# Optimization experiments

Hardware: AMD Instinct MI355X
Metric: run time of the kernel (lower is better)

Reference implementation:

```python
import math
import jax
import jax.numpy as jnp
from jax import lax

D_MODEL = 1024
BATCH = 32
SEQ = 256
DEPTH = 2
DEC_BATCH = 8
DEC_SEQ = 1024
PAST_LEN = 256

GRID_W = 64
ROPE_BASE = 10000.0
RMS_EPS = 1e-6
Q_BLOCK = 128

H_A = 8
QK_NOPE = 64
QK_ROPE = 32
V_HD_A = 64
Q_LORA = 256
KV_LORA = 128
H_B = 4
DIFF_HD = 64
DIFF_VD = 2 * DIFF_HD
H_C = 8
DK_C = 64
DV_C = D_MODEL // H_C
MLSTM_CHUNK = 64
I_BIAS_INIT = -2.0
F_BIAS_INIT = 3.0
D_FF = -(-8 * D_MODEL // (3 * 256)) * 256

IN_AB = Q_LORA + KV_LORA + QK_ROPE + 3 * H_B * 2 * DIFF_HD
OUT_AB = H_A * V_HD_A + H_B * DIFF_VD
IN_C = 2 * H_C * DK_C + 2 * H_C * DV_C + 4 * H_C
N_EVEN = (DEPTH + 1) // 2
N_ODD = DEPTH // 2


def rms_norm(x, g):
    xf = x.astype(jnp.float32)
    y = xf * lax.rsqrt(jnp.mean(xf * xf, axis=-1, keepdims=True) + RMS_EPS)
    return (y * g.astype(jnp.float32)).astype(x.dtype)


def rope1d(x, pos):
    half = x.shape[-1] // 2
    freqs = jnp.power(ROPE_BASE, -jnp.arange(half, dtype=jnp.float32) / half)
    ang = pos[:, None] * freqs[None, :]
    cos = jnp.cos(ang).astype(x.dtype)
    sin = jnp.sin(ang).astype(x.dtype)
    x1, x2 = x[..., :half], x[..., half:]
    return jnp.concatenate([x1 * cos - x2 * sin, x1 * sin + x2 * cos], axis=-1)


def rope2d(x, rows, cols):
    h = x.shape[-1] // 2
    return jnp.concatenate([rope1d(x[..., :h], rows), rope1d(x[..., h:], cols)], axis=-1)


def rope2d_pair(x, rows, cols):
    return jnp.concatenate([rope2d(x[..., :DIFF_HD], rows, cols), rope2d(x[..., DIFF_HD:], rows, cols)], axis=-1)


def grid_positions(n_tok):
    n_rows = n_tok // GRID_W
    t = jnp.arange(n_rows * GRID_W)
    return (t // GRID_W).astype(jnp.float32), (t % GRID_W).astype(jnp.float32)


def softmax_probs(q, k, scale):
    s = jnp.einsum('bhqd,bhkd->bhqk', q, k).astype(jnp.float32) * scale
    return jax.nn.softmax(s, axis=-1)


def map_query_blocks(fn, *qs):
    B, H, T, _ = qs[0].shape
    nb = T // Q_BLOCK
    blocks = tuple(q.reshape(B, H, nb, Q_BLOCK, q.shape[-1]).transpose(2, 0, 1, 3, 4) for q in qs)
    out = lax.map(lambda qb: fn(*qb), blocks)
    return out.transpose(1, 2, 0, 3, 4).reshape(B, H, T, out.shape[-1])


def adaln(cond, w, b):
    return jnp.split((jax.nn.silu(cond) @ w + b)[:, None, :], 6, axis=-1)


def modulate(x, g, shift, scale):
    return rms_norm(x, g) * (1.0 + scale) + shift


def swiglu(h, w_in, w_out):
    a, b = jnp.split(h @ w_in, 2, axis=-1)
    return (jax.nn.silu(a) * b) @ w_out


def even_mixer(h, w_in, g_ql, g_kvl, w_uq, w_ukv, lam_vec, g_sub, w_out, lam_init, pos=None, ctx=None):
    B, T, _ = h.shape
    c0 = Q_LORA
    c1 = c0 + KV_LORA
    c2 = c1 + QK_ROPE
    c3 = c2 + H_B * 2 * DIFF_HD
    c4 = c3 + H_B * 2 * DIFF_HD
    cq, ckv, kr, dq, dk, dv = jnp.split(h @ w_in, [c0, c1, c2, c3, c4], axis=-1)
    ckv = rms_norm(ckv, g_kvl)
    qa = (rms_norm(cq, g_ql) @ w_uq).reshape(B, T, H_A, QK_NOPE + QK_ROPE).transpose(0, 2, 1, 3)
    q_nope, q_rope = qa[..., :QK_NOPE], qa[..., QK_NOPE:]
    dq = dq.reshape(B, T, H_B, 2 * DIFF_HD).transpose(0, 2, 1, 3)
    dk = dk.reshape(B, T, H_B, 2 * DIFF_HD).transpose(0, 2, 1, 3)
    dv = dv.reshape(B, T, H_B, DIFF_VD).transpose(0, 2, 1, 3)
    own = (ckv, kr, dk, dv)
    if pos is None:
        ckv_all, kr_all, dk_all, dv_all = own
    else:
        rows, cols = pos
        q_rope = rope2d(q_rope, rows, cols)
        dq = rope2d_pair(dq, rows, cols)
        ckv_c, kr_c, dk_c, dv_c = ctx
        ckv_all = jnp.concatenate([ckv, ckv_c], axis=1)
        kr_all = jnp.concatenate([rope2d(kr, rows, cols), kr_c], axis=1)
        dk_all = jnp.concatenate([rope2d_pair(dk, rows, cols), dk_c], axis=2)
        dv_all = jnp.concatenate([dv, dv_c], axis=2)
    K = ckv_all.shape[1]
    kv = (ckv_all @ w_ukv).reshape(B, K, H_A, QK_NOPE + V_HD_A).transpose(0, 2, 1, 3)
    k_a = jnp.concatenate([kv[..., :QK_NOPE], jnp.broadcast_to(kr_all[:, None], (B, H_A, K, QK_ROPE))], axis=-1)
    v_a = kv[..., QK_NOPE:]
    q_a = jnp.concatenate([q_nope, q_rope], axis=-1)
    scale_a = (QK_NOPE + QK_ROPE) ** -0.5

    def mla_block(qb):
        p = softmax_probs(qb, k_a, scale_a)
        return jnp.einsum('bhqk,bhkd->bhqd', p.astype(v_a.dtype), v_a)

    out_a = map_query_blocks(mla_block, q_a)
    lv = lam_vec.astype(jnp.float32)
    lam = jnp.exp(jnp.sum(lv[0] * lv[1])) - jnp.exp(jnp.sum(lv[2] * lv[3])) + lam_init
    k1, k2 = dk_all[..., :DIFF_HD], dk_all[..., DIFF_HD:]
    scale_b = DIFF_HD ** -0.5

    def diff_block(q1, q2):
        p = softmax_probs(q1, k1, scale_b) - lam * softmax_probs(q2, k2, scale_b)
        return jnp.einsum('bhqk,bhkd->bhqd', p.astype(dv_all.dtype), dv_all)

    out_b = map_query_blocks(diff_block, dq[..., :DIFF_HD], dq[..., DIFF_HD:])
    out_b = rms_norm(out_b, g_sub) * (1.0 - lam_init)
    merged = jnp.concatenate([out_a.transpose(0, 2, 1, 3).reshape(B, T, H_A * V_HD_A),
                              out_b.transpose(0, 2, 1, 3).reshape(B, T, H_B * DIFF_VD)], axis=-1)
    return merged @ w_out, own


def mlstm_chunked(q, k, v, li, lf, C0, n0, m0):
    B, H, T, dk = q.shape
    dv = v.shape[-1]
    L = MLSTM_CHUNK
    nc = T // L
    f32 = jnp.float32
    qc = q.astype(f32).reshape(B, H, nc, L, dk)
    kc = k.astype(f32).reshape(B, H, nc, L, dk)
    vc = v.astype(f32).reshape(B, H, nc, L, dv)
    lic = li.reshape(B, H, nc, L)
    b = jnp.cumsum(lf.reshape(B, H, nc, L), axis=-1)
    g = b[..., -1]
    a = g[..., None] - b + lic
    a_max = jnp.max(a, axis=-1)
    w = jnp.exp(a - a_max[..., None])
    kv_chunk = jnp.einsum('bhcl,bhcld,bhcle->bhcde', w, kc, vc)
    kn_chunk = jnp.einsum('bhcl,bhcld->bhcd', w, kc)

    def step(carry, inp):
        C, n, m = carry
        g_j, am_j, kv_j, kn_j = inp
        m_new = jnp.maximum(g_j + m, am_j)
        s_old = jnp.exp(g_j + m - m_new)
        s_new = jnp.exp(am_j - m_new)
        C_new = s_old[..., None, None] * C + s_new[..., None, None] * kv_j
        n_new = s_old[..., None] * n + s_new[..., None] * kn_j
        return (C_new, n_new, m_new), (C, n, m)

    xs = (jnp.moveaxis(g, 2, 0), jnp.moveaxis(a_max, 2, 0), jnp.moveaxis(kv_chunk, 2, 0), jnp.moveaxis(kn_chunk, 2, 0))
    init = (C0.astype(f32), n0.astype(f32), m0.astype(f32))
    (Cf, nf, mf), (Cp, np_, mp) = lax.scan(step, init, xs)
    Cp = jnp.moveaxis(Cp, 0, 2)
    np_ = jnp.moveaxis(np_, 0, 2)
    mp = jnp.moveaxis(mp, 0, 2)
    mask = jnp.tril(jnp.ones((L, L), dtype=bool))
    dlog = jnp.where(mask, b[..., :, None] - b[..., None, :] + lic[..., None, :], -jnp.inf)
    m_inter = b + mp[..., None]
    m_t = jnp.maximum(m_inter, jnp.max(dlog, axis=-1))
    s = jnp.einsum('bhcld,bhcsd->bhcls', qc, kc) * jnp.exp(dlog - m_t[..., None])
    inter = jnp.exp(m_inter - m_t)
    num = jnp.einsum('bhcls,bhcse->bhcle', s, vc) + inter[..., None] * jnp.einsum('bhcld,bhcde->bhcle', qc, Cp)
    den = jnp.sum(s, axis=-1) + inter * jnp.einsum('bhcld,bhcd->bhcl', qc, np_)
    h = num / jnp.maximum(jnp.abs(den), jnp.exp(-m_t))[..., None]
    return h.reshape(B, H, T, dv), Cf, nf, mf


def odd_mixer(h, w_in, b_gate, g_norm, w_out, C0, n0, m0):
    B, T, _ = h.shape
    s0 = H_C * DK_C
    q, k, v, o, gates = jnp.split(h @ w_in, [s0, 2 * s0, 2 * s0 + H_C * DV_C, 2 * s0 + 2 * H_C * DV_C], axis=-1)

    def heads(x, d):
        return x.reshape(B, T, H_C, d).transpose(0, 2, 1, 3)

    q = heads(q, DK_C)
    k = heads(k, DK_C) * (DK_C ** -0.5)
    v = heads(v, DV_C)
    gts = (gates.astype(jnp.float32) + b_gate.astype(jnp.float32)).reshape(B, T, 4, H_C).transpose(2, 0, 3, 1)
    li_f, lf_f = gts[0], jax.nn.log_sigmoid(gts[1])
    li_b, lf_b = gts[2], jax.nn.log_sigmoid(gts[3])
    h_f, Cf, nf, mf = mlstm_chunked(q, k, v, li_f, lf_f, C0[:, 0], n0[:, 0], m0[:, 0])

    def flip(x):
        return jnp.flip(x, axis=2)

    h_b, Cb, nb, mb = mlstm_chunked(flip(q), flip(k), flip(v), flip(li_b), flip(lf_b), C0[:, 1], n0[:, 1], m0[:, 1])
    hs = rms_norm(h_f + flip(h_b), g_norm).transpose(0, 2, 1, 3).reshape(B, T, H_C * DV_C)
    y = (hs.astype(h.dtype) * jax.nn.sigmoid(o)) @ w_out
    return y, (jnp.stack([Cf, Cb], axis=1), jnp.stack([nf, nb], axis=1), jnp.stack([mf, mb], axis=1))


def setup_inputs(seed: int = 0) -> dict:
    key = jax.random.key(seed)
    ks = iter(jax.random.split(key, 40))

    def nrm(shape, scale=1.0):
        return scale * jax.random.normal(next(ks), shape, jnp.float32)

    def gain(shape):
        return 1.0 + nrm(shape, 0.05)

    gate_offsets = jnp.repeat(jnp.array([I_BIAS_INIT, F_BIAS_INIT, I_BIAS_INIT, F_BIAS_INIT], jnp.float32), H_C)
    return {
        'x_prompt': nrm((BATCH, SEQ, D_MODEL)),
        'x_sample': nrm((DEC_BATCH, DEC_SEQ, D_MODEL)),
        'cache_mla_ckv': nrm((DEC_BATCH, N_EVEN, PAST_LEN, KV_LORA)),
        'cache_mla_krope': nrm((DEC_BATCH, N_EVEN, PAST_LEN, QK_ROPE)),
        'cache_diff_k': nrm((DEC_BATCH, N_EVEN, H_B, PAST_LEN, 2 * DIFF_HD)),
        'cache_diff_v': nrm((DEC_BATCH, N_EVEN, H_B, PAST_LEN, DIFF_VD)),
        'state_mlstm_C': nrm((DEC_BATCH, N_ODD, 2, H_C, DK_C, DV_C), 0.3),
        'state_mlstm_n': nrm((DEC_BATCH, N_ODD, 2, H_C, DK_C), 0.3),
        'state_mlstm_m': nrm((DEC_BATCH, N_ODD, 2, H_C)),
        'c': nrm((DEC_BATCH, D_MODEL)),
        'c_ctx': nrm((D_MODEL,)),
        'w_ada': nrm((DEPTH, D_MODEL, 6 * D_MODEL), 0.5 * D_MODEL ** -0.5),
        'b_ada': nrm((DEPTH, 6 * D_MODEL), 0.1),
        'g_mix': gain((DEPTH, D_MODEL)),
        'g_ffn': gain((DEPTH, D_MODEL)),
        'w_ffn_in': nrm((DEPTH, D_MODEL, 2 * D_FF), D_MODEL ** -0.5),
        'w_ffn_out': nrm((DEPTH, D_FF, D_MODEL), D_FF ** -0.5),
        'w_in_ab': nrm((N_EVEN, D_MODEL, IN_AB), D_MODEL ** -0.5),
# ... rest of the reference not shown
```

## Files before the change

kernel.hip:

```cpp
#include <hip/hip_runtime.h>
#include <hip/hip_cooperative_groups.h>
#include <cstdio>
#include <cstdint>
namespace cg = cooperative_groups;
__device__ __forceinline__ int ltid() { int t = threadIdx.x; asm volatile("" : "+v"(t)); return t; }
__device__ __forceinline__ int lbid() { int b = blockIdx.x; asm volatile("" : "+s"(b)); return b; }
#define MK_COOP 1
namespace pg8 {
#define PG8_LAS __attribute__((address_space(3)))
typedef unsigned short bf16_t;
typedef short bf16x8 __attribute__((ext_vector_type(8)));
typedef float f32x4 __attribute__((ext_vector_type(4)));
typedef unsigned u32x4 __attribute__((ext_vector_type(4)));
constexpr int BM = 256, BK = 64, HALF = 128, HTB = HALF * BK * 2  , STAGE_BYTES = 8 * HTB, NXCD = 8, WGM = 8;

__host__ __device__ __forceinline__ int lds_byte(int r, int c) { const int st = (r >> 4) * 2 + (c >> 5), rr = r & 15, cc = c & 31, ob = rr * 64 + cc * 2; return st * 1024 + (ob ^ (((ob >> 9) & 1) << 5)); }
__host__ __device__ __forceinline__ void stage_rc(int b, int& R, int& C) { const int st = b / 1024, sb = b % 1024, swz = sb ^ (((sb >> 9) & 1) << 5); R = (st >> 1) * 16 + swz / 64; C = (st & 1) * 32 + (swz % 64) / 2; }
__host__ __device__ __forceinline__ int perm32(int rho) { const int n = rho >> 4, i = rho & 15; return 8 * (i >> 2) + 4 * n + (i & 3); }

struct Unit { int pm, pn; };
struct Gemm { const bf16_t* A; const bf16_t* Bt; int M, N, K; };

struct StaticOrder {
    int nM, nN, nwg, G, c;
// ... 665 lines not shown
        for (int g = 0; g < 4; ++g) {
            const f32x4 gv = *(const f32x4*)(gs + dvt * 32 + g * 8 + 4 * hi);
            u32x2 w; w.x = pk2(o[dvt][4 * g] * rstd * gv.x, o[dvt][4 * g + 1] * rstd * gv.y); w.y = pk2(o[dvt][4 * g + 2] * rstd * gv.z, o[dvt][4 * g + 3] * rstd * gv.w);
            *(u32x2*)(op + dvt * 32 + g * 8) = w;
        }
}

__device__ __forceinline__ void phase_attn(const Args& a, LAS unsigned char* lds) {
    const int lane = ltid() & 63, G = gridDim.x;
    const float* lv = a.in[22];
    const float lam = expf(wave_sum(lv[lane] * lv[64 + lane])) - expf(wave_sum(lv[128 + lane] * lv[192 + lane])) + 0.2f;
    for (int Lx = lbid(); Lx < 1024; Lx += G) {
        const int s = Lx >> 8, i = Lx & 255;
        if (i < 128) {
            if (s == 0) attn_diff_unit(a, lds, true, i >> 4, (i >> 2) & 3, i & 3, lam);
            else if (s == 1) attn_mla_unit(a, lds, false, i >> 3, i & 7, 0);
        } else {
            const int j = i - 128;
            if (s < 2) { const int u = 2 * j + s; attn_mla_unit(a, lds, true, u >> 5, (u >> 2) & 7, u & 3); }
            else if (s == 2) attn_mla_unit(a, lds, false, i >> 3, i & 7, 0);
            else attn_diff_unit(a, lds, false, j >> 2, j & 3, 0, lam);
        }
    }
}

__device__ __forceinline__ void scan_unit(const Args& a, LAS unsigned char* lds, bool isS, int b, int h, int dir) {
    unsigned char* ws = a.ws;
    const int tid = ltid(), lane = tid & 63, wave = tid >> 6, r32 = lane & 31, hi = lane >> 5;
    const bf16* Y2 = (const bf16*)(ws + WS_Y);
    bf16* CP = (bf16*)(a.out + OUT_Y); float* NP = (float*)(ws + WS_NP); float* MP = (float*)(ws + WS_MP);
    const float* bg = a.in[26];
    const int T = isS ? 1024 : 256, nc = isS ? 16 : 4, tok0 = isS ? NPROMPT + b * 1024 : b * 256;
    const int cpbase = isS ? 2048 + ((b * 8 + h) * 2 + dir) * 16 : ((b * 8 + h) * 2 + dir) * 4;
    LAS bf16* kT = (LAS bf16*)lds; LAS bf16* vT = kT + 64 * 72; LAS float* sW = (LAS float*)(vT + 128 * 72); LAS float* sSc = sW + 64;
    const int dt = wave & 1, et = wave >> 1;
    f32x16 C; float nst = 0.f, mst = 0.f;
#pragma unroll
    for (int r = 0; r < 16; ++r) C[r] = 0.f;
    if (isS) {
        const size_t sb = (size_t)((b * 2 + dir) * 8 + h);
        const float* C0 = a.in[6] + sb * 8192;
#pragma unroll
        for (int r = 0; r < 16; ++r) C[r] = C0[(size_t)(32 * dt + (r & 3) + 8 * (r >> 2) + 4 * hi) * 128 + 32 * et + r32];
        nst = a.in[7][sb * 64 + lane]; mst = a.in[8][sb];
    }
    const float bgi = bg[(2 * dir) * 8 + h], bgf = bg[(2 * dir + 1) * 8 + h];
    for (int c = 0; c < nc; ++c) {
        if (wave == 0) {
            const int tok = tok0 + (dir ? T - 1 - (64 * c + lane) : 64 * c + lane);
            const bf16* yr = Y2 + (size_t)tok * 3328 + 3072;
            const float gi = bf2f(yr[(2 * dir) * 8 + h]) + bgi, gf = bf2f(yr[(2 * dir + 1) * 8 + h]) + bgf;
            const float lf = log_sigmoid(gf);
            const float bc = scan_sum(lf, lane); const float g = __shfl(bc, 63);
            const float aa = g - bc + gi; const float amax = wave_max(aa);
            sW[lane] = expf(aa - amax) * 0.125f;
            if (lane == 0) { sSc[0] = g; sSc[1] = amax; }
        }
        __syncthreads();
        const float g = sSc[0], amax = sSc[1];
        {
            const int j = tid >> 3, dc = tid & 7; const int tok = tok0 + (dir ? T - 1 - (64 * c + j) : 64 * c + j);
            const u32x4 kw = *(const u32x4*)(Y2 + (size_t)tok * 3328 + 512 + h * 64 + dc * 8); const float wj = sW[j];
            LAS bf16* kp = kT + (dc * 8) * 72 + j;
            kp[0] = (bf16)f2bf(bflo(kw.x) * wj); kp[72] = (bf16)f2bf(bfhi(kw.x) * wj); kp[144] = (bf16)f2bf(bflo(kw.y) * wj); kp[216] = (bf16)f2bf(bfhi(kw.y) * wj);
            kp[288] = (bf16)f2bf(bflo(kw.z) * wj); kp[360] = (bf16)f2bf(bfhi(kw.z) * wj); kp[432] = (bf16)f2bf(bflo(kw.w) * wj); kp[504] = (bf16)f2bf(bfhi(kw.w) * wj);
#pragma unroll
            for (int q = 0; q < 2; ++q) {
                const int p = tid + q * 512, jv = p >> 4, cc = p & 15; const int tokv = tok0 + (dir ? T - 1 - (64 * c + jv) : 64 * c + jv);
                const u32x4 vw = *(const u32x4*)(Y2 + (size_t)tokv * 3328 + 1024 + h * 128 + cc * 8);
                LAS bf16* vp = vT + (cc * 8) * 72 + jv;
                vp[0] = (bf16)(vw.x & 0xffffu); vp[72] = (bf16)(vw.x >> 16); vp[144] = (bf16)(vw.y & 0xffffu); vp[216] = (bf16)(vw.y >> 16);
                vp[288] = (bf16)(vw.z & 0xffffu); vp[360] = (bf16)(vw.z >> 16); vp[432] = (bf16)(vw.w & 0xffffu); vp[504] = (bf16)(vw.w >> 16);
            }
        }
        __syncthreads();
        f32x16 kv;
#pragma unroll
        for (int r = 0; r < 16; ++r) kv[r] = 0.f;
#pragma unroll
        for (int lc = 0; lc < 4; ++lc) {
            const bf16x8 A = *(const LAS bf16x8*)(kT + (32 * dt + r32) * 72 + 16 * lc + 8 * hi);
            const bf16x8 B = *(const LAS bf16x8*)(vT + (32 * et + r32) * 72 + 16 * lc + 8 * hi);
            kv = mfma32(A, B, kv);
        }
        float kn = 0.f;
        if (wave == 0) {
#pragma unroll
            for (int q = 0; q < 8; ++q) { const u32x4 w = *(const LAS u32x4*)(kT + lane * 72 + q * 8);
                kn += (bflo(w.x) + bfhi(w.x)) + (bflo(w.y) + bfhi(w.y)) + (bflo(w.z) + bfhi(w.z)) + (bflo(w.w) + bfhi(w.w)); }
        }
        const int cpi = cpbase + c;
        bf16* cp = CP + (size_t)cpi * 8192 + (size_t)(32 * et + r32) * 64 + 32 * dt + 4 * hi;
#pragma unroll
        for (int g4 = 0; g4 < 4; ++g4) { u32x2 w; w.x = pk2(C[4 * g4], C[4 * g4 + 1]); w.y = pk2(C[4 * g4 + 2], C[4 * g4 + 3]); *(u32x2*)(cp + 8 * g4) = w; }
        if (wave == 0) { NP[(size_t)cpi * 64 + lane] = nst; if (lane == 0) MP[cpi] = mst; }
        const float mnew = fmaxf(g + mst, amax); const float so = expf(g + mst - mnew), sn = expf(amax - mnew);
#pragma unroll
        for (int r = 0; r < 16; ++r) C[r] = so * C[r] + sn * kv[r];
        nst = so * nst + sn * kn; mst = mnew;
        __syncthreads();
    }
    if (!isS) {
        const size_t sb = (size_t)((b * 2 + dir) * 8 + h);
        float* Co = a.out + OUT_C + sb * 8192;
#pragma unroll
        for (int r = 0; r < 16; ++r) Co[(size_t)(32 * dt + (r & 3) + 8 * (r >> 2) + 4 * hi) * 128 + 32 * et + r32] = C[r];
        if (wave == 0) { a.out[OUT_N + sb * 64 + lane] = nst; if (lane == 0) a.out[OUT_M + sb] = mst; }
    }
}
__device__ __forceinline__ void phase_scan(const Args& a, LAS unsigned char* lds) {
    const int G = gridDim.x;
    for (int Lx = lbid(); Lx < 1024; Lx += G) {
        const int s = Lx >> 8, i = Lx & 255;
        if (i < 128) { if (s == 0) scan_unit(a, lds, true, i >> 4, (i >> 1) & 7, i & 1); }
        else { const int v = (i - 128) * 4 + s; scan_unit(a, lds, false, v >> 4, (v >> 1) & 7, v & 1); }
    }
}

__device__ __forceinline__ void intra_unit(const Args& a, LAS unsigned char* lds, bool isS, int b, int h, int c) {
    unsigned char* ws = a.ws;
    const int tid = ltid(), lane = tid & 63, wave = tid >> 6, r32 = lane & 31, hi = lane >> 5;
    const bf16* Y2 = (const bf16*)(ws + WS_Y);
    const bf16* CP = (const bf16*)(a.out + OUT_Y); const float* NP = (const float*)(ws + WS_NP); const float* MP = (const float*)(ws + WS_MP);
    bf16* HS = (bf16*)(ws + WS_HS);
    const float* bg = a.in[26];
    const int nc = isS ? 16 : 4, tok0 = (isS ? NPROMPT + b * 1024 : b * 256) + 64 * c;
    const int cpb = isS ? 2048 + ((b * 8 + h) * 2) * 16 : ((b * 8 + h) * 2) * 4;
    LAS bf16* sQ = (LAS bf16*)lds; LAS bf16* sK = sQ + 64 * 72; LAS bf16* sVT = sK + 64 * 72;
    LAS float* sB = (LAS float*)(sVT + 128 * 72); LAS float* sU = sB + 128; LAS float* sMT = sU + 128; LAS float* sNP = sMT + 128; LAS float* sMp = sNP + 128; LAS float* sRed = sMp + 2;
    {
        const int l = tid >> 3, dc = tid & 7; const bf16* yr = Y2 + (size_t)(tok0 + l) * 3328 + h * 64 + dc * 8;
        *(LAS u32x4*)(sQ + l * 72 + dc * 8) = *(const u32x4*)yr;
        const u32x4 kw = *(const u32x4*)(yr + 512);
        u32x4 ks; ks.x = pk2(bflo(kw.x) * 0.125f, bfhi(kw.x) * 0.125f); ks.y = pk2(bflo(kw.y) * 0.125f, bfhi(kw.y) * 0.125f);
        ks.z = pk2(bflo(kw.z) * 0.125f, bfhi(kw.z) * 0.125f); ks.w = pk2(bflo(kw.w) * 0.125f, bfhi(kw.w) * 0.125f);
        *(LAS u32x4*)(sK + l * 72 + dc * 8) = ks;
#pragma unroll
        for (int q = 0; q < 2; ++q) {
            const int p = tid + q * 512, lv = p >> 4, cc = p & 15;
            const u32x4 vw = *(const u32x4*)(Y2 + (size_t)(tok0 + lv) * 3328 + 1024 + h * 128 + cc * 8);
            LAS bf16* vp = sVT + (cc * 8) * 72 + lv;
            vp[0] = (bf16)(vw.x & 0xffffu); vp[72] = (bf16)(vw.x >> 16); vp[144] = (bf16)(vw.y & 0xffffu); vp[216] = (bf16)(vw.y >> 16);
            vp[288] = (bf16)(vw.z & 0xffffu); vp[360] = (bf16)(vw.z >> 16); vp[432] = (bf16)(vw.w & 0xffffu); vp[504] = (bf16)(vw.w >> 16);
        }
    }
    if (wave < 2) {
        const int dir = wave; const int l = dir ? 63 - lane : lane;
        const int cpi = cpb + dir * nc + (dir ? nc - 1 - c : c);
        const bf16* yr = Y2 + (size_t)(tok0 + l) * 3328 + 3072;
        const float gi = bf2f(yr[(2 * dir) * 8 + h]) + bg[(2 * dir) * 8 + h], gf = bf2f(yr[(2 * dir + 1) * 8 + h]) + bg[(2 * dir + 1) * 8 + h];
        const float bc = scan_sum(log_sigmoid(gf), lane);
        const float u = gi - bc; const float mx = scan_max(u, lane);
        const float mp = MP[cpi];
        sB[dir * 64 + l] = bc; sU[dir * 64 + l] = u; sMT[dir * 64 + l] = bc + fmaxf(mp, mx);
        sNP[dir * 64 + lane] = NP[(size_t)cpi * 64 + lane];
        if (lane == 0) sMp[dir] = mp;
    }
    __syncthreads();
    const int lt = wave & 1, et = wave >> 1, l = 32 * lt + r32;
    const int prow = (r32 & ~12) | (((r32 >> 2) & 1) << 3) | (((r32 >> 3) & 1) << 2);
    bf16x8 qf[4];
#pragma unroll
    for (int dc = 0; dc < 4; ++dc) qf[dc] = *(const LAS bf16x8*)(sQ + l * 72 + 16 * dc + 8 * hi);
    f32x16 hsum;
#pragma unroll
    for (int r = 0; r < 16; ++r) hsum[r] = 0.f;
#pragma unroll 1
    for (int dir = 0; dir < 2; ++dir) {
        const int cpi = cpb + dir * nc + (dir ? nc - 1 - c : c);
        f32x16 s0, s1, nacc, iacc;
#pragma unroll
        for (int r = 0; r < 16; ++r) { s0[r] = 0.f; s1[r] = 0.f; nacc[r] = 0.f; iacc[r] = 0.f; }
#pragma unroll
        for (int dc = 0; dc < 4; ++dc) {
            const bf16x8 k0 = *(const LAS bf16x8*)(sK + prow * 72 + 16 * dc + 8 * hi);
            const bf16x8 k1 = *(const LAS bf16x8*)(sK + (32 + prow) * 72 + 16 * dc + 8 * hi);
            s0 = mfma32(k0, qf[dc], s0); s1 = mfma32(k1, qf[dc], s1);
        }
        const bf16* cp = CP + (size_t)cpi * 8192 + (size_t)(32 * et + r32) * 64 + 8 * hi;
#pragma unroll
        for (int dc = 0; dc < 4; ++dc) { const bf16x8 cf = *(const bf16x8*)(cp + 16 * dc); iacc = mfma32(cf, qf[dc], iacc); }
        const float bl = sB[dir * 64 + l], mtl = sMT[dir * 64 + l], mp = sMp[dir];
        const float base = bl - mtl;
        float dsum = 0.f;
#pragma unroll
        for (int r = 0; r < 16; ++r) {
            const int si0 = 16 * (r >> 3) + 8 * hi + (r & 7), si1 = 32 + si0;
            const bool ok0 = dir ? (si0 >= l) : (si0 <= l), ok1 = dir ? (si1 >= l) : (si1 <= l);
            const float e0 = __expf(base + sU[dir * 64 + si0]), e1 = __expf(base + sU[dir * 64 + si1]);
            s0[r] = ok0 ? s0[r] * e0 : 0.f; s1[r] = ok1 ? s1[r] * e1 : 0.f; dsum += s0[r] + s1[r];
        }
        bf16x8 pf[4];
        pf[0] = pack8(s0[0], s0[1], s0[2], s0[3], s0[4], s0[5], s0[6], s0[7]); pf[1] = pack8(s0[8], s0[9], s0[10], s0[11], s0[12], s0[13], s0[14], s0[15]);
        pf[2] = pack8(s1[0], s1[1], s1[2], s1[3], s1[4], s1[5], s1[6], s1[7]); pf[3] = pack8(s1[8], s1[9], s1[10], s1[11], s1[12], s1[13], s1[14], s1[15]);
#pragma unroll
        for (int kc = 0; kc < 4; ++kc) { const bf16x8 v = *(const LAS bf16x8*)(sVT + (32 * et + r32) * 72 + 16 * kc + 8 * hi); nacc = mfma32(v, pf[kc], nacc); }
        float qn = 0.f;
#pragma unroll
        for (int q = 0; q < 4; ++q) {
            const u32x4 w = *(const LAS u32x4*)(sQ + l * 72 + 32 * hi + 8 * q); const LAS float* np = sNP + dir * 64 + 32 * hi + 8 * q;
            qn += bflo(w.x) * np[0] + bfhi(w.x) * np[1] + bflo(w.y) * np[2] + bfhi(w.y) * np[3] + bflo(w.z) * np[4] + bfhi(w.z) * np[5] + bflo(w.w) * np[6] + bfhi(w.w) * np[7];
        }
        qn += __shfl_xor(qn, 32); dsum += __shfl_xor(dsum, 32);
        const float inter = expf(bl + mp - mtl);
        const float den = dsum + inter * qn;
        const float inv = 1.f / fmaxf(fabsf(den), expf(-mtl));
#pragma unroll
        for (int r = 0; r < 16; ++r) hsum[r] += (nacc[r] + inter * iacc[r]) * inv;
    }
    float ss = 0.f;
#pragma unroll
    for (int r = 0; r < 16; ++r) ss += hsum[r] * hsum[r];
    ss += __shfl_xor(ss, 32);
    if (hi == 0) sRed[et * 64 + l] = ss;
    __syncthreads();
    const float tot = (sRed[l] + sRed[64 + l]) + (sRed[128 + l] + sRed[192 + l]);
    const float rstd = rsqrtf(tot * (1.f / 128.f) + RMS_EPS);
    const float* gn = a.in[27];
    const bf16* orow = Y2 + (size_t)(tok0 + l) * 3328 + 2048 + h * 128 + 32 * et + 4 * hi;
    bf16* hrow = HS + (size_t)(tok0 + l) * 1024 + h * 128 + 32 * et + 4 * hi;
#pragma unroll
    for (int g4 = 0; g4 < 4; ++g4) {
        const u32x2 ow = *(const u32x2*)(orow + 8 * g4); const f32x4 gv = *(const f32x4*)(gn + 32 * et + 4 * hi + 8 * g4);
        const float o0 = bflo(ow.x), o1 = bfhi(ow.x), o2 = bflo(ow.y), o3 = bfhi(ow.y);
        u32x2 w;
        w.x = pk2(hsum[4 * g4] * rstd * gv.x / (1.f + __expf(-o0)), hsum[4 * g4 + 1] * rstd * gv.y / (1.f + __expf(-o1)));
        w.y = pk2(hsum[4 * g4 + 2] * rstd * gv.z / (1.f + __expf(-o2)), hsum[4 * g4 + 3] * rstd * gv.w / (1.f + __expf(-o3)));
        *(u32x2*)(hrow + 8 * g4) = w;
    }
    __syncthreads();
}
__device__ __forceinline__ void phase_intra(const Args& a, LAS unsigned char* lds) {
    const int G = gridDim.x;
    for (int U = lbid(); U < 2048; U += G) {
        if (U < 1024) intra_unit(a, lds, false, U >> 5, (U >> 2) & 7, U & 3);
        else { const int v = U - 1024; intra_unit(a, lds, true, v >> 7, (v >> 4) & 7, v & 15); }
    }
}

template <int M, int N, int K, class Epi>
__device__ __forceinline__ void run_gemm(LAS unsigned char* lds, const bf16* A, const bf16* Bt, const Epi& E) {
    pg8::Gemm g{A, Bt, M, N, K}; pg8::StaticOrder S; S.init(M, N, (int)gridDim.x, lbid());
    pg8::gemm_phase<Epi, pg8::StaticOrder, true, true>((PG8_LAS unsigned char*)lds, g, S, E);
}
template <int N, int K>
__device__ __forceinline__ void gemm_plain(LAS unsigned char* lds, unsigned char* ws, size_t offA, size_t offB, size_t offO, int dummy) {
    pg8::EpiBf16<0> E{(bf16*)(ws + offO), N, nullptr, 0, 0, 1.f};
    run_gemm<MTOK, N, K>(lds, (const bf16*)(ws + offA), (const bf16*)(ws + offB), E);
}
template <int K>
__device__ __forceinline__ void gemm_gate(const Args& a, LAS unsigned char* lds, unsigned char* ws, size_t offA, size_t offB, bool fromInput, int L, int goff) {
    float* X = (float*)(ws + WS_X);
    EpiGate E{fromInput ? a.in[0] : X, fromInput ? a.in[1] : X + (size_t)NPROMPT * 1024, X, (const float*)(ws + WS_MOD) + (size_t)L * 9 * 6144 + goff};
    run_gemm<MTOK, 1024, K>(lds, (const bf16*)(ws + offA), (const bf16*)(ws + offB), E);
}

__global__ void __launch_bounds__(NTHREADS, 2) fwd_kernel(Args a) {
    extern __shared__ __attribute__((aligned(16))) unsigned char lds_raw[];
    LAS unsigned char* lds = (LAS unsigned char*)lds_raw;
    const int lo = a.ph_lo, hi = a.ph_hi;
    if (threadIdx.x < 16) ((LAS unsigned*)(lds + LDSCTL_OFF))[threadIdx.x] = 0u;
    __syncthreads();
    XcdBarrier bar = xcd_barrier_post((unsigned*)(a.ws + WS_BAR), (volatile LAS unsigned*)(lds + LDSCTL_OFF) + 8);
#define PHASE(k, ...) if (lo <= (k) && (k) < hi) { unsigned char* ws = a.ws; asm volatile("" : "+s"(ws)); __VA_ARGS__; if ((k) + 1 < hi) { if (hi > 1000) cg::this_grid().sync(); else xcd_barrier(bar); } }
    PHASE(0, phase_prep(a, lds))
    PHASE(1, phase_rowwise(a, 1))
    PHASE(2, (gemm_plain<2048, 1024>(lds, ws, WS_H, WS_W_INAB, WS_Y, 0)))
    PHASE(3, phase_split(a))
    PHASE(4, { gemm_plain<768, 256>(lds, ws, WS_CQN, WS_W_UQ, WS_QA, 0);
               pg8::EpiBf16<0> E{(bf16*)(ws + WS_KVA), 1024, nullptr, 0, 0, 1.f};
               run_gemm<KVROWS, 1024, 256>(lds, (const bf16*)(ws + WS_CKVA), (const bf16*)(ws + WS_W_UKV), E); })
    PHASE(5, phase_attn(a, lds))
    PHASE(6, gemm_gate<1024>(a, lds, ws, WS_MERGED, WS_W_OUTAB, true, 0, 2048))
    PHASE(7, phase_rowwise(a, 7))
    PHASE(8, { EpiSwiGLU E{(bf16*)(ws + WS_HID)}; run_gemm<MTOK, 5632, 1024>(lds, (const bf16*)(ws + WS_H), (const bf16*)(ws + WS_W_FFI), E); })
    PHASE(9, gemm_gate<2816>(a, lds, ws, WS_HID, WS_W_FFO, false, 0, 5120))
    PHASE(10, phase_rowwise(a, 10))
    PHASE(11, (gemm_plain<3328, 1024>(lds, ws, WS_H, WS_W_INC, WS_Y, 0)))
    PHASE(12, phase_scan(a, lds))
    PHASE(13, phase_intra(a, lds))
    PHASE(14, gemm_gate<1024>(a, lds, ws, WS_HS, WS_W_OUTC, false, 1, 2048))
    PHASE(15, phase_rowwise(a, 15))
    PHASE(16, { EpiSwiGLU E{(bf16*)(ws + WS_HID)}; run_gemm<MTOK, 5632, 1024>(lds, (const bf16*)(ws + WS_H), (const bf16*)(ws + WS_W_FFI) + (size_t)5632 * 1024, E); })
    PHASE(17, gemm_gate<2816>(a, lds, ws, WS_HID, WS_W_FFO + (size_t)1024 * 2816 * 2, false, 1, 5120))
    PHASE(18, phase_rowwise(a, 18))
#undef PHASE
}

#ifndef MK_COOP
#define MK_COOP 1
#endif
constexpr int NPHASES = 19;
extern "C" void kernel_launch(void* const* d_in, const int* in_sizes, int n_in, void* d_out, int out_size, void* d_ws, size_t ws_size, hipStream_t stream) {
    static int grid = 0;
    if (grid == 0) {
        if (n_in != 30 || ws_size < WS_END) { fprintf(stderr, "kernel_launch: unexpected n_in %d / ws_size %zu\n", n_in, ws_size); grid = -1; return; }
        int dev = 0, cus = 0, per_cu = 0;
        hipGetDevice(&dev); hipDeviceGetAttribute(&cus, hipDeviceAttributeMultiprocessorCount, dev);
        if (hipFuncSetAttribute((const void*)fwd_kernel, hipFuncAttributeMaxDynamicSharedMemorySize, LDS_BYTES) != hipSuccess) { fprintf(stderr, "kernel_launch: hipFuncSetAttribute failed\n"); grid = -1; return; }
        if (hipOccupancyMaxActiveBlocksPerMultiprocessor(&per_cu, (const void*)fwd_kernel, NTHREADS, LDS_BYTES) != hipSuccess || per_cu < 1) per_cu = 1;
        (void)hipGetLastError();
        grid = cus * 1;
    }
    if (grid < 0) return;
    (void)hipMemsetAsync((char*)d_ws + WS_BAR, 0, WS_BAR_BYTES, stream);
    Args a{};
    for (int i = 0; i < 30; ++i) a.in[i] = (const float*)d_in[i];
    a.out = (float*)d_out; a.ws = (unsigned char*)d_ws;
#if MK_COOP
    a.ph_lo = 0; a.ph_hi = NPHASES;
    void* args[] = {&a};
    hipError_t e = hipLaunchCooperativeKernel((const void*)fwd_kernel, dim3(grid), dim3(NTHREADS), args, LDS_BYTES, stream);
    if (e != hipSuccess) fprintf(stderr, "cooperative launch failed: %s (grid %d)\n", hipGetErrorString(e), grid);
#else
    for (int ph = 0; ph < NPHASES; ++ph) {
        a.ph_lo = ph; a.ph_hi = ph + 1;
        hipLaunchKernelGGL(fwd_kernel, dim3(grid), dim3(NTHREADS), LDS_BYTES, stream, a);
    }
#endif
// ... 2 lines not shown
```

Before: 1.398 ms.

## Software-pipeline mLSTM scan and intra-chunk phases with prefetch and double buffering

The scan unit now computes all chunk gate weights up front across waves, double-buffers the k/v LDS tiles, and prefetches the next chunk's k/v into registers while the current chunk's MFMA runs, which removes one barrier per chunk. The intra-chunk phase is folded into a persistent loop that prefetches the next unit's q/k/v, gates and normaliser state into registers during the current unit's compute, and hoists the global loads of the carried state. Kernel args are reloaded per phase from the kernarg segment to shorten register live ranges. The cost is more registers and LDS, which could lower occupancy.

Result: faster. 1.357 ms (-3.0%).

```diff
diff --git a/kernel.hip b/kernel.hip
--- a/kernel.hip
+++ b/kernel.hip
@@ -721,7 +721,7 @@
     const float* bg = a.in[26];
     const int T = isS ? 1024 : 256, nc = isS ? 16 : 4, tok0 = isS ? NPROMPT + b * 1024 : b * 256;
     const int cpbase = isS ? 2048 + ((b * 8 + h) * 2 + dir) * 16 : ((b * 8 + h) * 2 + dir) * 4;
-    LAS bf16* kT = (LAS bf16*)lds; LAS bf16* vT = kT + 64 * 72; LAS float* sW = (LAS float*)(vT + 128 * 72); LAS float* sSc = sW + 64;
+    LAS bf16* kT0 = (LAS bf16*)lds; LAS bf16* vT0 = kT0 + 2 * 64 * 72; LAS float* sW = (LAS float*)(vT0 + 2 * 128 * 72); LAS float* sG = sW + 16 * 64; LAS float* sA = sG + 16;
     const int dt = wave & 1, et = wave >> 1;
     f32x16 C; float nst = 0.f, mst = 0.f;
 #pragma unroll
@@ -734,35 +734,37 @@
         nst = a.in[7][sb * 64 + lane]; mst = a.in[8][sb];
     }
     const float bgi = bg[(2 * dir) * 8 + h], bgf = bg[(2 * dir + 1) * 8 + h];
+    for (int c = wave; c < nc; c += 8) {
+        const int tok = tok0 + (dir ? T - 1 - (64 * c + lane) : 64 * c + lane);
+        const bf16* yr = Y2 + (size_t)tok * 3328 + 3072;
+        const float gi = bf2f(yr[(2 * dir) * 8 + h]) + bgi, gf = bf2f(yr[(2 * dir + 1) * 8 + h]) + bgf;
+        const float bc = scan_sum(log_sigmoid(gf), lane); const float g = __shfl(bc, 63);
+        const float aa = g - bc + gi; const float amax = wave_max(aa);
+        sW[c * 64 + lane] = expf(aa - amax) * 0.125f;
+        if (lane == 0) { sG[c] = g; sA[c] = amax; }
+    }
+    u32x4 kraw, vraw0, vraw1;
+#define SC_LOAD(c) do { const int tk_ = tok0 + (dir ? T - 1 - (64 * (c) + lane) : 64 * (c) + lane); const bf16* yr_ = Y2 + (size_t)tk_ * 3328 + h * 64 + wave * 8; \
+        kraw = *(const u32x4*)(yr_ + 512); vraw0 = *(const u32x4*)(yr_ + 1024 + h * 64); vraw1 = *(const u32x4*)(yr_ + 1024 + h * 64 + 64); } while (0)
+    SC_LOAD(0);
+    __syncthreads();
     for (int c = 0; c < nc; ++c) {
-        if (wave == 0) {
-            const int tok = tok0 + (dir ? T - 1 - (64 * c + lane) : 64 * c + lane);
-            const bf16* yr = Y2 + (size_t)tok * 3328 + 3072;
-            const float gi = bf2f(yr[(2 * dir) * 8 + h]) + bgi, gf = bf2f(yr[(2 * dir + 1) * 8 + h]) + bgf;
-            const float lf = log_sigmoid(gf);
-            const float bc = scan_sum(lf, lane); const float g = __shfl(bc, 63);
-            const float aa = g - bc + gi; const float amax = wave_max(aa);
-            sW[lane] = expf(aa - amax) * 0.125f;
-            if (lane == 0) { sSc[0] = g; sSc[1] = amax; }
+        LAS bf16* kT = kT0 + (c & 1) * (64 * 72); LAS bf16* vT = vT0 + (c & 1) * (128 * 72);
+        {
+            const float wj = sW[c * 64 + lane];
+            LAS bf16* kp = kT + (wave * 8) * 72 + lane;
+            kp[0] = (bf16)f2bf(bflo(kraw.x) * wj); kp[72] = (bf16)f2bf(bfhi(kraw.x) * wj); kp[144] = (bf16)f2bf(bflo(kraw.y) * wj); kp[216] = (bf16)f2bf(bfhi(kraw.y) * wj);
+            kp[288] = (bf16)f2bf(bflo(kraw.z) * wj); kp[360] = (bf16)f2bf(bfhi(kraw.z) * wj); kp[432] = (bf16)f2bf(bflo(kraw.w) * wj); kp[504] = (bf16)f2bf(bfhi(kraw.w) * wj);
+            LAS bf16* vp = vT + (wave * 8) * 72 + lane;
+            vp[0] = (bf16)(vraw0.x & 0xffffu); vp[72] = (bf16)(vraw0.x >> 16); vp[144] = (bf16)(vraw0.y & 0xffffu); vp[216] = (bf16)(vraw0.y >> 16);
+            vp[288] = (bf16)(vraw0.z & 0xffffu); vp[360] = (bf16)(vraw0.z >> 16); vp[432] = (bf16)(vraw0.w & 0xffffu); vp[504] = (bf16)(vraw0.w >> 16);
+            vp += 64 * 72;
+            vp[0] = (bf16)(vraw1.x & 0xffffu); vp[72] = (bf16)(vraw1.x >> 16); vp[144] = (bf16)(vraw1.y & 0xffffu); vp[216] = (bf16)(vraw1.y >> 16);
+            vp[288] = (bf16)(vraw1.z & 0xffffu); vp[360] = (bf16)(vraw1.z >> 16); vp[432] = (bf16)(vraw1.w & 0xffffu); vp[504] = (bf16)(vraw1.w >> 16);
         }
         __syncthreads();
-        const float g = sSc[0], amax = sSc[1];
-        {
-            const int j = tid >> 3, dc = tid & 7; const int tok = tok0 + (dir ? T - 1 - (64 * c + j) : 64 * c + j);
-            const u32x4 kw = *(const u32x4*)(Y2 + (size_t)tok * 3328 + 512 + h * 64 + dc * 8); const float wj = sW[j];
-            LAS bf16* kp = kT + (dc * 8) * 72 + j;
-            kp[0] = (bf16)f2bf(bflo(kw.x) * wj); kp[72] = (bf16)f2bf(bfhi(kw.x) * wj); kp[144] = (bf16)f2bf(bflo(kw.y) * wj); kp[216] = (bf16)f2bf(bfhi(kw.y) * wj);
-            kp[288] = (bf16)f2bf(bflo(kw.z) * wj); kp[360] = (bf16)f2bf(bfhi(kw.z) * wj); kp[432] = (bf16)f2bf(bflo(kw.w) * wj); kp[504] = (bf16)f2bf(bfhi(kw.w) * wj);
-#pragma unroll
-            for (int q = 0; q < 2; ++q) {
-                const int p = tid + q * 512, jv = p >> 4, cc = p & 15; const int tokv = tok0 + (dir ? T - 1 - (64 * c + jv) : 64 * c + jv);
-                const u32x4 vw = *(const u32x4*)(Y2 + (size_t)tokv * 3328 + 1024 + h * 128 + cc * 8);
-                LAS bf16* vp = vT + (cc * 8) * 72 + jv;
-                vp[0] = (bf16)(vw.x & 0xffffu); vp[72] = (bf16)(vw.x >> 16); vp[144] = (bf16)(vw.y & 0xffffu); vp[216] = (bf16)(vw.y >> 16);
-                vp[288] = (bf16)(vw.z & 0xffffu); vp[360] = (bf16)(vw.z >> 16); vp[432] = (bf16)(vw.w & 0xffffu); vp[504] = (bf16)(vw.w >> 16);
-            }
-        }
-        __syncthreads();
+        if (c + 1 < nc) SC_LOAD(c + 1);
+        const float g = sG[c], amax = sA[c];
         f32x16 kv;
 #pragma unroll
         for (int r = 0; r < 16; ++r) kv[r] = 0.f;
@@ -787,8 +789,9 @@
 #pragma unroll
         for (int r = 0; r < 16; ++r) C[r] = so * C[r] + sn * kv[r];
         nst = so * nst + sn * kn; mst = mnew;
-        __syncthreads();
-    }
+    }
+#undef SC_LOAD
+    __syncthreads();
     if (!isS) {
         const size_t sb = (size_t)((b * 2 + dir) * 8 + h);
         float* Co = a.out + OUT_C + sb * 8192;
@@ -806,125 +809,128 @@
     }
 }
 
-__device__ __forceinline__ void intra_unit(const Args& a, LAS unsigned char* lds, bool isS, int b, int h, int c) {
+__device__ __forceinline__ void phase_intra(const Args& a, LAS unsigned char* lds) {
     unsigned char* ws = a.ws;
-    const int tid = ltid(), lane = tid & 63, wave = tid >> 6, r32 = lane & 31, hi = lane >> 5;
+    const int tid = ltid(), lane = tid & 63, wave = tid >> 6, r32 = lane & 31, hi = lane >> 5, G = gridDim.x;
     const bf16* Y2 = (const bf16*)(ws + WS_Y);
     const bf16* CP = (const bf16*)(a.out + OUT_Y); const float* NP = (const float*)(ws + WS_NP); const float* MP = (const float*)(ws + WS_MP);
     bf16* HS = (bf16*)(ws + WS_HS);
     const float* bg = a.in[26];
-    const int nc = isS ? 16 : 4, tok0 = (isS ? NPROMPT + b * 1024 : b * 256) + 64 * c;
-    const int cpb = isS ? 2048 + ((b * 8 + h) * 2) * 16 : ((b * 8 + h) * 2) * 4;
     LAS bf16* sQ = (LAS bf16*)lds; LAS bf16* sK = sQ + 64 * 72; LAS bf16* sVT = sK + 64 * 72;
     LAS float* sB = (LAS float*)(sVT + 128 * 72); LAS float* sU = sB + 128; LAS float* sMT = sU + 128; LAS float* sNP = sMT + 128; LAS float* sMp = sNP + 128; LAS float* sRed = sMp + 2;
-    {
-        const int l = tid >> 3, dc = tid & 7; const bf16* yr = Y2 + (size_t)(tok0 + l) * 3328 + h * 64 + dc * 8;
-        *(LAS u32x4*)(sQ + l * 72 + dc * 8) = *(const u32x4*)yr;
-        const u32x4 kw = *(const u32x4*)(yr + 512);
-        u32x4 ks; ks.x = pk2(bflo(kw.x) * 0.125f, bfhi(kw.x) * 0.125f); ks.y = pk2(bflo(kw.y) * 0.125f, bfhi(kw.y) * 0.125f);
-        ks.z = pk2(bflo(kw.z) * 0.125f, bfhi(kw.z) * 0.125f); ks.w = pk2(bflo(kw.w) * 0.125f, bfhi(kw.w) * 0.125f);
-        *(LAS u32x4*)(sK + l * 72 + dc * 8) = ks;
-#pragma unroll
-        for (int q = 0; q < 2; ++q) {
-            const int p = tid + q * 512, lv = p >> 4, cc = p & 15;
-            const u32x4 vw = *(const u32x4*)(Y2 + (size_t)(tok0 + lv) * 3328 + 1024 + h * 128 + cc * 8);
-            LAS bf16* vp = sVT + (cc * 8) * 72 + lv;
-            vp[0] = (bf16)(vw.x & 0xffffu); vp[72] = (bf16)(vw.x >> 16); vp[144] = (bf16)(vw.y & 0xffffu); vp[216] = (bf16)(vw.y >> 16);
-            vp[288] = (bf16)(vw.z & 0xffffu); vp[360] = (bf16)(vw.z >> 16); vp[432] = (bf16)(vw.w & 0xffffu); vp[504] = (bf16)(vw.w >> 16);
-        }
-    }
-    if (wave < 2) {
-        const int dir = wave; const int l = dir ? 63 - lane : lane;
-        const int cpi = cpb + dir * nc + (dir ? nc - 1 - c : c);
-        const bf16* yr = Y2 + (size_t)(tok0 + l) * 3328 + 3072;
-        const float gi = bf2f(yr[(2 * dir) * 8 + h]) + bg[(2 * dir) * 8 + h], gf = bf2f(yr[(2 * dir + 1) * 8 + h]) + bg[(2 * dir + 1) * 8 + h];
-        const float bc = scan_sum(log_sigmoid(gf), lane);
-        const float u = gi - bc; const float mx = scan_max(u, lane);
-        const float mp = MP[cpi];
-        sB[dir * 64 + l] = bc; sU[dir * 64 + l] = u; sMT[dir * 64 + l] = bc + fmaxf(mp, mx);
-        sNP[dir * 64 + lane] = NP[(size_t)cpi * 64 + lane];
-        if (lane == 0) sMp[dir] = mp;
-    }
-    __syncthreads();
     const int lt = wave & 1, et = wave >> 1, l = 32 * lt + r32;
     const int prow = (r32 & ~12) | (((r32 >> 2) & 1) << 3) | (((r32 >> 3) & 1) << 2);
-    bf16x8 qf[4];
-#pragma unroll
-    for (int dc = 0; dc < 4; ++dc) qf[dc] = *(const LAS bf16x8*)(sQ + l * 72 + 16 * dc + 8 * hi);
-    f32x16 hsum;
-#pragma unroll
-    for (int r = 0; r < 16; ++r) hsum[r] = 0.f;
+    const int gdir = wave & 1, gl = gdir ? 63 - lane : lane;
+    u32x4 qraw, kraw, vraw0, vraw1; float pgi = 0.f, pgf = 0.f, pmp = 0.f, pnp = 0.f;
+#define IN_DECODE(U) int tok0, cpb, nc, c, h; do { if ((U) < 1024) { const int b_ = (U) >> 5; h = ((U) >> 2) & 7; c = (U) & 3; nc = 4; tok0 = b_ * 256 + 64 * c; cpb = ((b_ * 8 + h) * 2) * 4; } \
+        else { const int v_ = (U) - 1024, b_ = v_ >> 7; h = (v_ >> 4) & 7; c = v_ & 15; nc = 16; tok0 = NPROMPT + b_ * 1024 + 64 * c; cpb = 2048 + ((b_ * 8 + h) * 2) * 16; } } while (0)
+#define IN_LOAD() do { const bf16* yr_ = Y2 + (size_t)(tok0 + (tid >> 3)) * 3328 + h * 64 + (tid & 7) * 8; qraw = *(const u32x4*)yr_; kraw = *(const u32x4*)(yr_ + 512); \
+        const bf16* yv_ = Y2 + (size_t)(tok0 + lane) * 3328 + 1024 + h * 128 + wave * 8; vraw0 = *(const u32x4*)yv_; vraw1 = *(const u32x4*)(yv_ + 64); \
+        if (wave < 2) { const int cpi_ = cpb + gdir * nc + (gdir ? nc - 1 - c : c); const bf16* yg_ = Y2 + (size_t)(tok0 + gl) * 3328 + 3072; \
+            pgi = bf2f(yg_[(2 * gdir) * 8 + h]) + bg[(2 * gdir) * 8 + h]; pgf = bf2f(yg_[(2 * gdir + 1) * 8 + h]) + bg[(2 * gdir + 1) * 8 + h]; pmp = MP[cpi_]; pnp = NP[(size_t)cpi_ * 64 + lane]; } } while (0)
+    int U = lbid();
+    if (U < 2048) { IN_DECODE(U); IN_LOAD(); }
+    for (; U < 2048; U += G) {
+        int ctok0, ccpb, cnc, cc_, ch;
+        { IN_DECODE(U); ctok0 = tok0; ccpb = cpb; cnc = nc; cc_ = c; ch = h; }
+        {
+            const int ls = tid >> 3, dc = tid & 7;
+            *(LAS u32x4*)(sQ + ls * 72 + dc * 8) = qraw;
+            u32x4 ks; ks.x = pk2(bflo(kraw.x) * 0.125f, bfhi(kraw.x) * 0.125f); ks.y = pk2(bflo(kraw.y) * 0.125f, bfhi(kraw.y) * 0.125f);
+            ks.z = pk2(bflo(kraw.z) * 0.125f, bfhi(kraw.z) * 0.125f); ks.w = pk2(bflo(kraw.w) * 0.125f, bfhi(kraw.w) * 0.125f);
+            *(LAS u32x4*)(sK + ls * 72 + dc * 8) = ks;
+            LAS bf16* vp = sVT + (wave * 8) * 72 + lane;
+            vp[0] = (bf16)(vraw0.x & 0xffffu); vp[72] = (bf16)(vraw0.x >> 16); vp[144] = (bf16)(vraw0.y & 0xffffu); vp[216] = (bf16)(vraw0.y >> 16);
+            vp[288] = (bf16)(vraw0.z & 0xffffu); vp[360] = (bf16)(vraw0.z >> 16); vp[432] = (bf16)(vraw0.w & 0xffffu); vp[504] = (bf16)(vraw0.w >> 16);
+            vp += 64 * 72;
+            vp[0] = (bf16)(vraw1.x & 0xffffu); vp[72] = (bf16)(vraw1.x >> 16); vp[144] = (bf16)(vraw1.y & 0xffffu); vp[216] = (bf16)(vraw1.y >> 16);
+            vp[288] = (bf16)(vraw1.z & 0xffffu); vp[360] = (bf16)(vraw1.z >> 16); vp[432] = (bf16)(vraw1.w & 0xffffu); vp[504] = (bf16)(vraw1.w >> 16);
+        }
+        if (wave < 2) {
+            const float bc = scan_sum(log_sigmoid(pgf), lane);
+            const float u = pgi - bc; const float mx = scan_max(u, lane);
+            sB[gdir * 64 + gl] = bc; sU[gdir * 64 + gl] = u; sMT[gdir * 64 + gl] = bc + fmaxf(pmp, mx);
+            sNP[gdir * 64 + lane] = pnp;
+            if (lane == 0) sMp[gdir] = pmp;
+        }
+        __syncthreads();
+        if (U + G < 2048) { IN_DECODE(U + G); IN_LOAD(); }
+        bf16x8 qf[4];
+#pragma unroll
+        for (int dc = 0; dc < 4; ++dc) qf[dc] = *(const LAS bf16x8*)(sQ + l * 72 + 16 * dc + 8 * hi);
+        f32x16 hsum;
+#pragma unroll
+        for (int r = 0; r < 16; ++r) hsum[r] = 0.f;
 #pragma unroll 1
-    for (int dir = 0; dir < 2; ++dir) {
-        const int cpi = cpb + dir * nc + (dir ? nc - 1 - c : c);
-        f32x16 s0, s1, nacc, iacc;
-#pragma unroll
-        for (int r = 0; r < 16; ++r) { s0[r] = 0.f; s1[r] = 0.f; nacc[r] = 0.f; iacc[r] = 0.f; }
-#pragma unroll
-        for (int dc = 0; dc < 4; ++dc) {
-            const bf16x8 k0 = *(const LAS bf16x8*)(sK + prow * 72 + 16 * dc + 8 * hi);
-            const bf16x8 k1 = *(const LAS bf16x8*)(sK + (32 + prow) * 72 + 16 * dc + 8 * hi);
-            s0 = mfma32(k0, qf[dc], s0); s1 = mfma32(k1, qf[dc], s1);
-        }
-        const bf16* cp = CP + (size_t)cpi * 8192 + (size_t)(32 * et + r32) * 64 + 8 * hi;
-#pragma unroll
-        for (int dc = 0; dc < 4; ++dc) { const bf16x8 cf = *(const bf16x8*)(cp + 16 * dc); iacc = mfma32(cf, qf[dc], iacc); }
-        const float bl = sB[dir * 64 + l], mtl = sMT[dir * 64 + l], mp = sMp[dir];
-        const float base = bl - mtl;
-        float dsum = 0.f;
-#pragma unroll
-        for (int r = 0; r < 16; ++r) {
-            const int si0 = 16 * (r >> 3) + 8 * hi + (r & 7), si1 = 32 + si0;
-            const bool ok0 = dir ? (si0 >= l) : (si0 <= l), ok1 = dir ? (si1 >= l) : (si1 <= l);
-            const float e0 = __expf(base + sU[dir * 64 + si0]), e1 = __expf(base + sU[dir * 64 + si1]);
-            s0[r] = ok0 ? s0[r] * e0 : 0.f; s1[r] = ok1 ? s1[r] * e1 : 0.f; dsum += s0[r] + s1[r];
-        }
-        bf16x8 pf[4];
-        pf[0] = pack8(s0[0], s0[1], s0[2], s0[3], s0[4], s0[5], s0[6], s0[7]); pf[1] = pack8(s0[8], s0[9], s0[10], s0[11], s0[12], s0[13], s0[14], s0[15]);
-        pf[2] = pack8(s1[0], s1[1], s1[2], s1[3], s1[4], s1[5], s1[6], s1[7]); pf[3] = pack8(s1[8], s1[9], s1[10], s1[11], s1[12], s1[13], s1[14], s1[15]);
-#pragma unroll
-        for (int kc = 0; kc < 4; ++kc) { const bf16x8 v = *(const LAS bf16x8*)(sVT + (32 * et + r32) * 72 + 16 * kc + 8 * hi); nacc = mfma32(v, pf[kc], nacc); }
-        float qn = 0.f;
-#pragma unroll
-        for (int q = 0; q < 4; ++q) {
-            const u32x4 w = *(const LAS u32x4*)(sQ + l * 72 + 32 * hi + 8 * q); const LAS float* np = sNP + dir * 64 + 32 * hi + 8 * q;
-            qn += bflo(w.x) * np[0] + bfhi(w.x) * np[1] + bflo(w.y) * np[2] + bfhi(w.y) * np[3] + bflo(w.z) * np[4] + bfhi(w.z) * np[5] + bflo(w.w) * np[6] + bfhi(w.w) * np[7];
-        }
-        qn += __shfl_xor(qn, 32); dsum += __shfl_xor(dsum, 32);
-        const float inter = expf(bl + mp - mtl);
-        const float den = dsum + inter * qn;
-        const float inv = 1.f / fmaxf(fabsf(den), expf(-mtl));
-#pragma unroll
-        for (int r = 0; r < 16; ++r) hsum[r] += (nacc[r] + inter * iacc[r]) * inv;
-    }
-    float ss = 0.f;
-#pragma unroll
-    for (int r = 0; r < 16; ++r) ss += hsum[r] * hsum[r];
-    ss += __shfl_xor(ss, 32);
-    if (hi == 0) sRed[et * 64 + l] = ss;
-    __syncthreads();
-    const float tot = (sRed[l] + sRed[64 + l]) + (sRed[128 + l] + sRed[192 + l]);
-    const float rstd = rsqrtf(tot * (1.f / 128.f) + RMS_EPS);
-    const float* gn = a.in[27];
-    const bf16* orow = Y2 + (size_t)(tok0 + l) * 3328 + 2048 + h * 128 + 32 * et + 4 * hi;
-    bf16* hrow = HS + (size_t)(tok0 + l) * 1024 + h * 128 + 32 * et + 4 * hi;
-#pragma unroll
-    for (int g4 = 0; g4 < 4; ++g4) {
-        const u32x2 ow = *(const u32x2*)(orow + 8 * g4); const f32x4 gv = *(const f32x4*)(gn + 32 * et + 4 * hi + 8 * g4);
-        const float o0 = bflo(ow.x), o1 = bfhi(ow.x), o2 = bflo(ow.y), o3 = bfhi(ow.y);
-        u32x2 w;
-        w.x = pk2(hsum[4 * g4] * rstd * gv.x / (1.f + __expf(-o0)), hsum[4 * g4 + 1] * rstd * gv.y / (1.f + __expf(-o1)));
-        w.y = pk2(hsum[4 * g4 + 2] * rstd * gv.z / (1.f + __expf(-o2)), hsum[4 * g4 + 3] * rstd * gv.w / (1.f + __expf(-o3)));
-        *(u32x2*)(hrow + 8 * g4) = w;
-    }
-    __syncthreads();
-}
-__device__ __forceinline__ void phase_intra(const Args& a, LAS unsigned char* lds) {
-    const int G = gridDim.x;
-    for (int U = lbid(); U < 2048; U += G) {
-        if (U < 1024) intra_unit(a, lds, false, U >> 5, (U >> 2) & 7, U & 3);
-        else { const int v = U - 1024; intra_unit(a, lds, true, v >> 7, (v >> 4) & 7, v & 15); }
-    }
+        for (int dir = 0; dir < 2; ++dir) {
+            const int cpi = ccpb + dir * cnc + (dir ? cnc - 1 - cc_ : cc_);
+            f32x16 s0, s1, nacc, iacc;
+#pragma unroll
+            for (int r = 0; r < 16; ++r) { s0[r] = 0.f; s1[r] = 0.f; nacc[r] = 0.f; iacc[r] = 0.f; }
+            const bf16* cp = CP + (size_t)cpi * 8192 + (size_t)(32 * et + r32) * 64 + 8 * hi;
+            bf16x8 cf[4];
+#pragma unroll
+            for (int dc = 0; dc < 4; ++dc) cf[dc] = *(const bf16x8*)(cp + 16 * dc);
+#pragma unroll
+            for (int dc = 0; dc < 4; ++dc) {
+                const bf16x8 k0 = *(const LAS bf16x8*)(sK + prow * 72 + 16 * dc + 8 * hi);
+                const bf16x8 k1 = *(const LAS bf16x8*)(sK + (32 + prow) * 72 + 16 * dc + 8 * hi);
+                s0 = mfma32(k0, qf[dc], s0); s1 = mfma32(k1, qf[dc], s1);
+            }
+#pragma unroll
+            for (int dc = 0; dc < 4; ++dc) iacc = mfma32(cf[dc], qf[dc], iacc);
+            const float bl = sB[dir * 64 + l], mtl = sMT[dir * 64 + l], mp = sMp[dir];
+            const float base = bl - mtl;
+            float dsum = 0.f;
+#pragma unroll
+            for (int r = 0; r < 16; ++r) {
+                const int si0 = 16 * (r >> 3) + 8 * hi + (r & 7), si1 = 32 + si0;
+                const bool ok0 = dir ? (si0 >= l) : (si0 <= l), ok1 = dir ? (si1 >= l) : (si1 <= l);
+                const float e0 = __expf(base + sU[dir * 64 + si0]), e1 = __expf(base + sU[dir * 64 + si1]);
+                s0[r] = ok0 ? s0[r] * e0 : 0.f; s1[r] = ok1 ? s1[r] * e1 : 0.f; dsum += s0[r] + s1[r];
+            }
+            bf16x8 pf[4];
+            pf[0] = pack8(s0[0], s0[1], s0[2], s0[3], s0[4], s0[5], s0[6], s0[7]); pf[1] = pack8(s0[8], s0[9], s0[10], s0[11], s0[12], s0[13], s0[14], s0[15]);
+            pf[2] = pack8(s1[0], s1[1], s1[2], s1[3], s1[4], s1[5], s1[6], s1[7]); pf[3] = pack8(s1[8], s1[9], s1[10], s1[11], s1[12], s1[13], s1[14], s1[15]);
+#pragma unroll
+            for (int kc = 0; kc < 4; ++kc) { const bf16x8 v = *(const LAS bf16x8*)(sVT + (32 * et + r32) * 72 + 16 * kc + 8 * hi); nacc = mfma32(v, pf[kc], nacc); }
+            float qn = 0.f;
+#pragma unroll
+            for (int q = 0; q < 4; ++q) {
+                const u32x4 w = *(const LAS u32x4*)(sQ + l * 72 + 32 * hi + 8 * q); const LAS float* np = sNP + dir * 64 + 32 * hi + 8 * q;
+                qn += bflo(w.x) * np[0] + bfhi(w.x) * np[1] + bflo(w.y) * np[2] + bfhi(w.y) * np[3] + bflo(w.z) * np[4] + bfhi(w.z) * np[5] + bflo(w.w) * np[6] + bfhi(w.w) * np[7];
+            }
+            qn += __shfl_xor(qn, 32); dsum += __shfl_xor(dsum, 32);
+            const float inter = __expf(bl + mp - mtl);
+            const float den = dsum + inter * qn;
+            const float inv = 1.f / fmaxf(fabsf(den), __expf(-mtl));
+#pragma unroll
+            for (int r = 0; r < 16; ++r) hsum[r] += (nacc[r] + inter * iacc[r]) * inv;
+        }
+        float ss = 0.f;
+#pragma unroll
+        for (int r = 0; r < 16; ++r) ss += hsum[r] * hsum[r];
+        ss += __shfl_xor(ss, 32);
+        if (hi == 0) sRed[et * 64 + l] = ss;
+        __syncthreads();
+        const float tot = (sRed[l] + sRed[64 + l]) + (sRed[128 + l] + sRed[192 + l]);
+        const float rstd = rsqrtf(tot * (1.f / 128.f) + RMS_EPS);
+        const float* gn = a.in[27];
+        const bf16* orow = Y2 + (size_t)(ctok0 + l) * 3328 + 2048 + ch * 128 + 32 * et + 4 * hi;
+        bf16* hrow = HS + (size_t)(ctok0 + l) * 1024 + ch * 128 + 32 * et + 4 * hi;
+#pragma unroll
+        for (int g4 = 0; g4 < 4; ++g4) {
+            const u32x2 ow = *(const u32x2*)(orow + 8 * g4); const f32x4 gv = *(const f32x4*)(gn + 32 * et + 4 * hi + 8 * g4);
+            const float o0 = bflo(ow.x), o1 = bfhi(ow.x), o2 = bflo(ow.y), o3 = bfhi(ow.y);
+            u32x2 w;
+            w.x = pk2(hsum[4 * g4] * rstd * gv.x / (1.f + __expf(-o0)), hsum[4 * g4 + 1] * rstd * gv.y / (1.f + __expf(-o1)));
+            w.y = pk2(hsum[4 * g4 + 2] * rstd * gv.z / (1.f + __expf(-o2)), hsum[4 * g4 + 3] * rstd * gv.w / (1.f + __expf(-o3)));
+            *(u32x2*)(hrow + 8 * g4) = w;
+        }
+        __syncthreads();
+    }
+#undef IN_DECODE
+#undef IN_LOAD
 }
 
 template <int M, int N, int K, class Epi>
@@ -944,14 +950,16 @@
     run_gemm<MTOK, 1024, K>(lds, (const bf16*)(ws + offA), (const bf16*)(ws + offB), E);
 }
 
-__global__ void __launch_bounds__(NTHREADS, 2) fwd_kernel(Args a) {
+__global__ void __launch_bounds__(NTHREADS, 2) fwd_kernel(Args a_in) {
+#if defined(__HIP_DEVICE_COMPILE__)
     extern __shared__ __attribute__((aligned(16))) unsigned char lds_raw[];
     LAS unsigned char* lds = (LAS unsigned char*)lds_raw;
-    const int lo = a.ph_lo, hi = a.ph_hi;
+    const __attribute__((address_space(4))) Args* kap = (const __attribute__((address_space(4))) Args*)__builtin_amdgcn_kernarg_segment_ptr();
+    const int lo = a_in.ph_lo, hi = a_in.ph_hi;
     if (threadIdx.x < 16) ((LAS unsigned*)(lds + LDSCTL_OFF))[threadIdx.x] = 0u;
     __syncthreads();
-    XcdBarrier bar = xcd_barrier_post((unsigned*)(a.ws + WS_BAR), (volatile LAS unsigned*)(lds + LDSCTL_OFF) + 8);
-#define PHASE(k, ...) if (lo <= (k) && (k) < hi) { unsigned char* ws = a.ws; asm volatile("" : "+s"(ws)); __VA_ARGS__; if ((k) + 1 < hi) { if (hi > 1000) cg::this_grid().sync(); else xcd_barrier(bar); } }
+    XcdBarrier bar = xcd_barrier_post((unsigned*)(a_in.ws + WS_BAR), (volatile LAS unsigned*)(lds + LDSCTL_OFF) + 8);
+#define PHASE(k, ...) if (lo <= (k) && (k) < hi) { const __attribute__((address_space(4))) Args* kp_ = kap; asm volatile("" : "+s"(kp_)); const Args a = *kp_; unsigned char* ws = a.ws; __VA_ARGS__; if ((k) + 1 < hi) { if (hi > 1000) cg::this_grid().sync(); else xcd_barrier(bar); } }
     PHASE(0, phase_prep(a, lds))
     PHASE(1, phase_rowwise(a, 1))
     PHASE(2, (gemm_plain<2048, 1024>(lds, ws, WS_H, WS_W_INAB, WS_Y, 0)))
@@ -974,6 +982,7 @@
     PHASE(17, gemm_gate<2816>(a, lds, ws, WS_HID, WS_W_FFO + (size_t)1024 * 2816 * 2, false, 1, 5120))
     PHASE(18, phase_rowwise(a, 18))
 #undef PHASE
+#endif
 }
 
 #ifndef MK_COOP
```
